# Kernel tuning notes

Hardware: AMD Instinct MI355X
Metric: run time of the kernel (lower is better)

## Reference

```python
"""Two-layer interleaved hybrid decoder trunk (causal).

Layer 0: macaron half-step SwiGLU -> Griffin recurrent block (RG-LRU) -> macaron half-step SwiGLU.
Layer 1: macaron half-step SwiGLU -> LongNet-style mixture of dilated sliding-window attentions
         (QK-norm, shared T5 relative-position bias, groups merged by softmax denominators) -> half-step SwiGLU.
Input  x: (BATCH, SEQ, D_MODEL) float32.  Output: (BATCH, SEQ, D_MODEL).
"""
import math
import jax, jax.numpy as jnp
from jax import lax

D_MODEL = 1024
BATCH = 8
SEQ = 2048
DEPTH = 2

N_MIXERS = 2
N_A_LAYERS = (DEPTH + 1) // 2
N_B_LAYERS = DEPTH // 2
RMS_EPS = 1e-6

D_FF = 2816
FFN_RES = 0.5

D_RNN = 1280
N_RNN_BLOCKS = 10
RNN_BLOCK = D_RNN // N_RNN_BLOCKS
CONV_WIDTH = 4
LRU_C = 8.0

HEAD_DIM = 64
HEADS_PER_GROUP = D_MODEL // HEAD_DIM
DILATION_GROUPS = ((128, 1), (512, 4), (2048, 16))
N_GROUPS = len(DILATION_GROUPS)
N_ATT_HEADS = N_GROUPS * HEADS_PER_GROUP
QKV_WIDTH = 3 * N_ATT_HEADS * HEAD_DIM
ATT_OUT_WIDTH = HEADS_PER_GROUP * HEAD_DIM
N_BUCKETS = 32
MAX_DISTANCE = 2048


def rms_norm(x, g):
    xf = x.astype(jnp.float32)
    y = xf * lax.rsqrt(jnp.mean(xf * xf, axis=-1, keepdims=True) + RMS_EPS)
    return (y * g.astype(jnp.float32)).astype(x.dtype)


def swiglu(x, w_in, w_out):
    gate, up = jnp.split(x @ w_in, 2, axis=-1)
    return (jax.nn.silu(gate) * up) @ w_out


def rglru_mixer(x, w_in, conv_w, conv_b, w_a, b_a, w_x, b_x, lam, w_out):
    B, S, _ = x.shape
    gate, u = jnp.split(x @ w_in, 2, axis=-1)
    up = jnp.pad(u, ((0, 0), (CONV_WIDTH - 1, 0), (0, 0)))
    conv = conv_b
    for k in range(CONV_WIDTH):
        conv = conv + up[:, k:k + S] * conv_w[k]
    uf = conv.astype(jnp.float32)
    ub = uf.reshape(B, S, N_RNN_BLOCKS, RNN_BLOCK)
    r = jax.nn.sigmoid(jnp.einsum('bsnc,ncd->bsnd', ub, w_a.astype(jnp.float32)).reshape(B, S, D_RNN) + b_a.astype(jnp.float32))
    i = jax.nn.sigmoid(jnp.einsum('bsnc,ncd->bsnd', ub, w_x.astype(jnp.float32)).reshape(B, S, D_RNN) + b_x.astype(jnp.float32))
    log_a = -LRU_C * r * jax.nn.softplus(-lam.astype(jnp.float32))
    a = jnp.exp(log_a)
    b = jnp.sqrt(-jnp.expm1(2.0 * log_a)) * (i * uf)

    def combine(left, right):
        a1, b1 = left
        a2, b2 = right
        return a1 * a2, a2 * b1 + b2

    _, h = lax.associative_scan(combine, (a, b), axis=1)
    y = h.astype(x.dtype) * jax.nn.gelu(gate)
    return y @ w_out


def t5_causal_bucket(dist):
    max_exact = N_BUCKETS // 2
    n = jnp.maximum(dist, 0)
    nf = jnp.maximum(n, 1).astype(jnp.float32)
    large = max_exact + (jnp.log(nf / max_exact) / math.log(MAX_DISTANCE / max_exact) * (N_BUCKETS - max_exact)).astype(jnp.int32)
    large = jnp.minimum(large, N_BUCKETS - 1)
    return jnp.where(n < max_exact, n, large)


def dilated_group(q, k, v, bias_tbl, window, dilation):
    B, S, H, Dh = q.shape
    d = dilation
    blk = window // dilation
    span = d * blk
    Sp = ((S + span - 1) // span) * span
    pad = ((0, 0), (0, Sp - S), (0, 0), (0, 0))
    L = Sp // d
    nb = L // blk

    def to_sub(t):
        t = jnp.pad(t, pad).reshape(B, L, d, H, Dh).transpose(0, 2, 1, 3, 4)
        return t.reshape(B, d, nb, blk, H, Dh)

    def with_prev(t):
        prev = jnp.pad(t, ((0, 0), (0, 0), (1, 0), (0, 0), (0, 0), (0, 0)))[:, :, :-1]
        return jnp.concatenate([prev, t], axis=3)

    qs = to_sub(q).astype(jnp.float32)
    ks = with_prev(to_sub(k)).astype(jnp.float32)
    vs = with_prev(to_sub(v))
    scores = jnp.einsum('brnqhc,brnkhc->brnhqk', qs, ks) * (HEAD_DIM ** -0.5)

    qi = jnp.arange(blk)[:, None]
    kj = jnp.arange(2 * blk)[None, :]
    dist = qi - kj + blk
    band = (dist >= 0) & (dist <= blk)
    key_exists = (jnp.arange(nb)[:, None, None] > 0) | (kj[None] >= blk)
    mask = (band[None] & key_exists)[:, None]
    bias = bias_tbl.astype(jnp.float32)[t5_causal_bucket(dist * d)].transpose(2, 0, 1)
    scores = jnp.where(mask, scores + bias, -jnp.inf)
    lse = jax.nn.logsumexp(scores, axis=-1)
    p = jnp.exp(scores - lse[..., None])
    o = jnp.einsum('brnhqk,brnkhc->brnqhc', p, vs.astype(jnp.float32))
    o = o.reshape(B, d, L, H, Dh).transpose(0, 2, 1, 3, 4).reshape(B, Sp, H, Dh)[:, :S]
    lse = lse.transpose(0, 1, 2, 4, 3).reshape(B, d, L, H).transpose(0, 2, 1, 3).reshape(B, Sp, H)[:, :S]
    return o, lse


def dilated_attention(x, w_qkv, q_gain, k_gain, rel_bias, w_o):
    B, S, _ = x.shape
    qkv = (x @ w_qkv).reshape(B, S, 3, N_GROUPS, HEADS_PER_GROUP, HEAD_DIM)
    q = rms_norm(qkv[:, :, 0], q_gain)
    k = rms_norm(qkv[:, :, 1], k_gain)
    v = qkv[:, :, 2]
    outs, lses = [], []
    for g, (window, dilation) in enumerate(DILATION_GROUPS):
        tbl = rel_bias[:, g * HEADS_PER_GROUP:(g + 1) * HEADS_PER_GROUP]
        o, lse = dilated_group(q[:, :, g], k[:, :, g], v[:, :, g], tbl, window, dilation)
        outs.append(o)
        lses.append(lse)
    wts = jax.nn.softmax(jnp.stack(lses, axis=0), axis=0)
    o = jnp.einsum('gbsh,gbshc->bshc', wts, jnp.stack(outs, axis=0))
    return o.reshape(B, S, ATT_OUT_WIDTH).astype(x.dtype) @ w_o


def setup_inputs(seed: int = 0) -> dict:
    key = jax.random.key(seed)
    ks = jax.random.split(key, 24)
    nrm = jax.random.normal
    f32 = jnp.float32
    x = nrm(ks[0], (BATCH, SEQ, D_MODEL), f32)
    norm_g = 1.0 + 0.05 * nrm(ks[1], (DEPTH, 3, D_MODEL), f32)
    ffn_w_in = nrm(ks[2], (DEPTH, 2, D_MODEL, 2 * D_FF), f32) * D_MODEL ** -0.5
    ffn_w_out = nrm(ks[3], (DEPTH, 2, D_FF, D_MODEL), f32) * D_FF ** -0.5
    rnn_w_in = nrm(ks[4], (N_A_LAYERS, D_MODEL, 2 * D_RNN), f32) * D_MODEL ** -0.5
    rnn_conv_w = nrm(ks[5], (N_A_LAYERS, CONV_WIDTH, D_RNN), f32) * CONV_WIDTH ** -0.5
    rnn_conv_b = 0.02 * nrm(ks[6], (N_A_LAYERS, D_RNN), f32)
    rnn_w_a = nrm(ks[7], (N_A_LAYERS, N_RNN_BLOCKS, RNN_BLOCK, RNN_BLOCK), f32) * RNN_BLOCK ** -0.5
    rnn_b_a = 0.02 * nrm(ks[8], (N_A_LAYERS, D_RNN), f32)
    rnn_w_x = nrm(ks[9], (N_A_LAYERS, N_RNN_BLOCKS, RNN_BLOCK, RNN_BLOCK), f32) * RNN_BLOCK ** -0.5
    rnn_b_x = 0.02 * nrm(ks[10], (N_A_LAYERS, D_RNN), f32)
    a_c = jax.random.uniform(ks[11], (N_A_LAYERS, D_RNN), f32, 0.9, 0.999)
    a_base = a_c ** (1.0 / LRU_C)
    rnn_lambda = jnp.log(a_base) - jnp.log1p(-a_base)
    rnn_w_out = nrm(ks[12], (N_A_LAYERS, D_RNN, D_MODEL), f32) * D_RNN ** -0.5
    att_w_qkv = nrm(ks[13], (N_B_LAYERS, D_MODEL, QKV_WIDTH), f32) * D_MODEL ** -0.5
    att_q_gain = 1.0 + 0.05 * nrm(ks[14], (N_B_LAYERS, HEAD_DIM), f32)
    att_k_gain = 1.0 + 0.05 * nrm(ks[15], (N_B_LAYERS, HEAD_DIM), f32)
    att_w_o = nrm(ks[16], (N_B_LAYERS, ATT_OUT_WIDTH, D_MODEL), f32) * ATT_OUT_WIDTH ** -0.5
    rel_bias = 0.5 * nrm(ks[17], (N_BUCKETS, N_ATT_HEADS), f32)
    return {'x': x, 'norm_g': norm_g, 'ffn_w_in': ffn_w_in, 'ffn_w_out': ffn_w_out,
            'rnn_w_in': rnn_w_in, 'rnn_conv_w': rnn_conv_w, 'rnn_conv_b': rnn_conv_b,
            'rnn_w_a': rnn_w_a, 'rnn_b_a': rnn_b_a, 'rnn_w_x': rnn_w_x, 'rnn_b_x': rnn_b_x,
            'rnn_lambda': rnn_lambda, 'rnn_w_out': rnn_w_out,
            'att_w_qkv': att_w_qkv, 'att_q_gain': att_q_gain, 'att_k_gain': att_k_gain,
            'att_w_o': att_w_o, 'rel_bias': rel_bias}


def reference(x, norm_g, ffn_w_in, ffn_w_out, rnn_w_in, rnn_conv_w, rnn_conv_b,
              rnn_w_a, rnn_b_a, rnn_w_x, rnn_b_x, rnn_lambda, rnn_w_out,
              att_w_qkv, att_q_gain, att_k_gain, att_w_o, rel_bias):
    for layer in range(DEPTH):
        g = norm_g[layer]
        x = x + FFN_RES * swiglu(rms_norm(x, g[0]), ffn_w_in[layer, 0], ffn_w_out[layer, 0])
        h = rms_norm(x, g[1])
        j = layer // N_MIXERS
        if layer % N_MIXERS == 0:
            x = x + rglru_mixer(h, rnn_w_in[j], rnn_conv_w[j], rnn_conv_b[j], rnn_w_a[j], rnn_b_a[j],
                                rnn_w_x[j], rnn_b_x[j], rnn_lambda[j], rnn_w_out[j])
        else:
            x = x + dilated_attention(h, att_w_qkv[j], att_q_gain[j], att_k_gain[j], rel_bias, att_w_o[j])
        x = x + FFN_RES * swiglu(rms_norm(x, g[2]), ffn_w_in[layer, 1], ffn_w_out[layer, 1])
    return x
```

## Files before the change

### kernel.hip

```cpp
#include <hip/hip_runtime.h>
#include <cstdio>
#include <cstdint>

#ifndef SINGLE_LAUNCH
#define SINGLE_LAUNCH 1
#define DUP_MASK 0u
#define DUP_N 1
#define DUP_EXTRA_BARRIERS 0
#define DUP_SKIP_EPI 0
#endif

namespace pg8 {
#define PG8_LAS __attribute__((address_space(3)))
typedef unsigned short bf16_t;
typedef short bf16x8 __attribute__((ext_vector_type(8)));
typedef float f32x4 __attribute__((ext_vector_type(4)));
typedef unsigned u32x4 __attribute__((ext_vector_type(4)));
constexpr int BM = 256, BK = 64, HALF = 128, HTB = HALF * BK * 2, STAGE_BYTES = 8 * HTB, NXCD = 8, WGM = 8;

__host__ __device__ __forceinline__ int lds_byte(int r, int c) { return (r >> 3) * 1024 + (r & 7) * 128 + ((((c >> 3) ^ (r & 7)) & 7) << 4) + (c & 7) * 2; }
__host__ __device__ __forceinline__ void stage_rc(int b, int& R, int& C) { const int sidx = b / 1024, w = b % 1024, rowin = w / 128, pch = (w % 128) / 16; R = sidx * 8 + rowin; C = ((pch ^ rowin) & 7) * 8; }
__host__ __device__ __forceinline__ int perm32(int rho) { const int n = rho >> 4, i = rho & 15; return 8 * (i >> 2) + 4 * n + (i & 3); }

struct Unit { int pm, pn; };
struct Gemm { const bf16_t* A; const bf16_t* Bt; int M, N, K; };

struct StaticOrder {
    int nM, nN, nwg, G, c;
    __host__ __device__ void init(int M, int N, int G_, int c_) { nM = M / BM; nN = N / BM; nwg = nM * nN; G = G_; c = c_; }
    __host__ __device__ bool next(int i, Unit& u) const {
        const long L = (long)i * G + c; if (L >= nwg) return false;
        int wgid = (int)L; { const int q = nwg / NXCD, r = nwg % NXCD, xcd = wgid % NXCD, off = wgid / NXCD; wgid = (xcd < r ? xcd * (q + 1) : r * (q + 1) + (xcd - r) * q) + off; }
        const int nig = WGM * nN, gid = wgid / nig, fm = gid * WGM, gsz = (nM - fm) < WGM ? (nM - fm) : WGM;
        u.pm = fm + ((wgid % nig) % gsz); u.pn = (wgid % nig) / gsz; return true;
    }
    __device__ __forceinline__ void a_ready(const Unit&) const {}
    __device__ __forceinline__ void done(const Unit&) const {}
};

__device__ __forceinline__ unsigned cvt_pk_bf16(float lo, float hi) { unsigned r; asm volatile("v_cvt_pk_bf16_f32 %0, %1, %2" : "=v"(r) : "v"(lo), "v"(hi)); return r; }

template <class Epi, class Sched, bool ALIGN_EPI = false, bool SP2 = false>
__device__ __forceinline__ void gemm_phase(PG8_LAS unsigned char* lds, const Gemm g, const Sched& S, const Epi& E) {
    int tid_ = threadIdx.x; asm volatile("" : "+v"(tid_));
    const int tid = tid_, wid = __builtin_amdgcn_readfirstlane(tid >> 6), lane = tid & 63, wr = wid >> 2, wc = wid & 3, fr = lane & 15, fq = lane >> 4;
    const int K = g.K, nt = K / BK;
    unsigned voffA[2], voffB[2];
#pragma unroll
    for (int i = 0; i < 2; ++i) { int R, C; stage_rc(tid * 16 + i * 8192, R, C); const int Rb = Epi::PERM ? ((R & ~31) + perm32(R & 31)) : R;
        voffA[i] = (unsigned)(R * K + C) * 2u; voffB[i] = (unsigned)(Rb * K + C) * 2u; }
    const size_t kstep = (size_t)(BK * 2);
    const size_t hstep = (size_t)HALF * K * 2;
    const size_t tstep = 2 * hstep;
    const unsigned ldsw = (unsigned)wid * 1024u;
    const int aoff = lds_byte(wr * 64 + fr, fq * 8), boff = lds_byte(wc * 32 + fr, fq * 8);
#define PG8_SA(b, h) (((b) * 2 + (h)) * HTB)
#define PG8_SB(b, h) ((4 + (b) * 2 + (h)) * HTB)
#define PG8_STAGE(bufoff, gbase, voff) do { _Pragma("unroll") for (int _i = 0; _i < 2; ++_i) \
        __builtin_amdgcn_global_load_lds((const unsigned*)((const char*)(gbase) + (voff)[_i]), (PG8_LAS unsigned*)(lds + (bufoff) + ldsw + _i * 8192), 16, 0, 0); } while (0)
#define PG8_LDA(dst, b, h) do { _Pragma("unroll") for (int m = 0; m < 4; ++m) _Pragma("unroll") for (int k = 0; k < 2; ++k) dst[m][k] = *(const PG8_LAS bf16x8*)(lds + PG8_SA(b, h) + (aoff ^ (k * 64)) + m * 2048); } while (0)
#define PG8_LDB(dst, b, h) do { _Pragma("unroll") for (int n = 0; n < 2; ++n) _Pragma("unroll") for (int k = 0; k < 2; ++k) dst[n][k] = *(const PG8_LAS bf16x8*)(lds + PG8_SB(b, h) + (boff ^ (k * 64)) + n * 2048); } while (0)
#define PG8_MMA(ai, bj, At, Bt) do { __builtin_amdgcn_s_setprio(1); _Pragma("unroll") for (int m = 0; m < 4; ++m) _Pragma("unroll") for (int n = 0; n < 2; ++n) _Pragma("unroll") for (int k = 0; k < 2; ++k) \
        acc[ai][bj][m][n] = __builtin_amdgcn_mfma_f32_16x16x32_bf16(Bt[n][k], At[m][k], acc[ai][bj][m][n], 0, 0, 0); __builtin_amdgcn_s_setprio(0); } while (0)
#define PG8_WAIT_V(n) asm volatile("s_waitcnt vmcnt(" #n ")" ::: "memory")
#define PG8_WAIT_L(n) asm volatile("s_waitcnt lgkmcnt(" #n ")" ::: "memory")
#define PG8_BAR __builtin_amdgcn_s_barrier()
#define PG8_SCHED __builtin_amdgcn_sched_barrier(0)
    Unit cur, nxt; int ui = 0;
    if (!S.next(0, cur)) return;
    f32x4 acc[2][2][4][2];
#pragma unroll
    for (int a = 0; a < 2; ++a)
#pragma unroll
        for (int b = 0; b < 2; ++b)
#pragma unroll
            for (int m = 0; m < 4; ++m)
#pragma unroll
                for (int n = 0; n < 2; ++n) acc[a][b][m][n] = (f32x4){0.f, 0.f, 0.f, 0.f};
    bf16x8 At[4][2], B0[2][2], B1[2][2];
    const char* cA = (const char*)g.A + (size_t)cur.pm * tstep; const char* cB = (const char*)g.Bt + (size_t)cur.pn * tstep;
    S.a_ready(cur);
    if constexpr (SP2) {
        PG8_STAGE(PG8_SB(0, 0), cB, voffB); PG8_STAGE(PG8_SB(0, 1), cB + hstep, voffB); PG8_STAGE(PG8_SA(0, 0), cA, voffA); PG8_STAGE(PG8_SA(0, 1), cA + hstep, voffA);
        if (wr == 1) PG8_BAR;
        PG8_WAIT_V(2); PG8_BAR;
        PG8_STAGE(PG8_SB(1, 0), cB + kstep, voffB); PG8_STAGE(PG8_SA(1, 0), cA + kstep, voffA); PG8_STAGE(PG8_SB(1, 1), cB + hstep + kstep, voffB);
        PG8_WAIT_V(6); PG8_BAR;
    } else {
        PG8_STAGE(PG8_SB(0, 0), cB, voffB); PG8_STAGE(PG8_SA(0, 0), cA, voffA); PG8_STAGE(PG8_SB(0, 1), cB + hstep, voffB); PG8_STAGE(PG8_SA(0, 1), cA + hstep, voffA);
        if (wr == 1) PG8_BAR;
        PG8_WAIT_V(4); PG8_BAR;
        PG8_STAGE(PG8_SB(1, 0), cB + kstep, voffB); PG8_STAGE(PG8_SA(1, 0), cA + kstep, voffA); PG8_STAGE(PG8_SB(1, 1), cB + hstep + kstep, voffB);
        PG8_WAIT_V(6); PG8_BAR;
    }
    for (;;) {
        const bool has_next = S.next(ui + 1, nxt);
        const char* nA = has_next ? (const char*)g.A + (size_t)nxt.pm * tstep : cA; const char* nB = has_next ? (const char*)g.Bt + (size_t)nxt.pn * tstep : cB;
        for (int t = 0; t < nt; t += 2) {
            const bool last = (t == nt - 2);
            const char* a1 = cA + (size_t)(t + 1) * kstep;
            const char* a2 = last ? nA : cA + (size_t)(t + 2) * kstep; const char* b2 = last ? nB : cB + (size_t)(t + 2) * kstep;
            const char* a3 = a2 + kstep; const char* b3 = b2 + kstep;
            if (last && has_next) S.a_ready(nxt);
            if constexpr (SP2) {
            PG8_LDB(B0, 0, 0); PG8_LDB(B1, 0, 1); PG8_SCHED; PG8_LDA(At, 0, 0); PG8_STAGE(PG8_SA(1, 1), a1 + hstep, voffA);
            PG8_WAIT_V(8); PG8_WAIT_L(0); PG8_BAR; PG8_MMA(0, 0, At, B0); PG8_MMA(0, 1, At, B1); PG8_BAR; PG8_SCHED;
            PG8_LDA(At, 0, 1); PG8_STAGE(PG8_SB(0, 0), b2, voffB); PG8_STAGE(PG8_SB(0, 1), b2 + hstep, voffB); PG8_STAGE(PG8_SA(0, 0), a2, voffA);
            PG8_WAIT_V(8); PG8_WAIT_L(0); PG8_BAR; PG8_MMA(1, 0, At, B0); PG8_MMA(1, 1, At, B1); PG8_BAR; PG8_SCHED;
            PG8_LDB(B0, 1, 0); PG8_LDB(B1, 1, 1); PG8_SCHED; PG8_LDA(At, 1, 0); PG8_STAGE(PG8_SA(0, 1), a2 + hstep, voffA);
            PG8_WAIT_V(8); PG8_WAIT_L(0); PG8_BAR; PG8_MMA(0, 0, At, B0); PG8_MMA(0, 1, At, B1); PG8_BAR; PG8_SCHED;
            PG8_LDA(At, 1, 1); PG8_STAGE(PG8_SB(1, 0), b3, voffB); PG8_STAGE(PG8_SB(1, 1), b3 + hstep, voffB); PG8_STAGE(PG8_SA(1, 0), a3, voffA);
            PG8_WAIT_V(8); PG8_WAIT_L(0); PG8_BAR; PG8_MMA(1, 0, At, B0); PG8_MMA(1, 1, At, B1); PG8_BAR; PG8_SCHED;
            } else {
            PG8_LDB(B0, 0, 0); PG8_SCHED; PG8_LDA(At, 0, 0); PG8_STAGE(PG8_SA(1, 1), a1 + hstep, voffA);
            PG8_WAIT_L(8); PG8_BAR; PG8_WAIT_L(0); PG8_MMA(0, 0, At, B0); PG8_BAR; PG8_SCHED;
            PG8_LDB(B1, 0, 1); PG8_STAGE(PG8_SB(0, 0), b2, voffB);
            PG8_BAR; PG8_WAIT_L(0); PG8_MMA(0, 1, At, B1); PG8_BAR;
            PG8_LDA(At, 0, 1); PG8_STAGE(PG8_SA(0, 0), a2, voffA);
            PG8_BAR; PG8_WAIT_L(0); PG8_MMA(1, 0, At, B0); PG8_BAR; PG8_SCHED;
            PG8_STAGE(PG8_SB(0, 1), b2 + hstep, voffB);
            PG8_WAIT_V(6); PG8_BAR; PG8_MMA(1, 1, At, B1); PG8_BAR;
            PG8_LDB(B0, 1, 0); PG8_SCHED; PG8_LDA(At, 1, 0); PG8_STAGE(PG8_SA(0, 1), a2 + hstep, voffA);
            PG8_WAIT_L(8); PG8_BAR; PG8_WAIT_L(0); PG8_MMA(0, 0, At, B0); PG8_BAR; PG8_SCHED;
            PG8_LDB(B1, 1, 1); PG8_STAGE(PG8_SB(1, 0), b3, voffB);
            PG8_BAR; PG8_WAIT_L(0); PG8_MMA(0, 1, At, B1); PG8_BAR;
            PG8_LDA(At, 1, 1); PG8_STAGE(PG8_SA(1, 0), a3, voffA);
            PG8_BAR; PG8_WAIT_L(0); PG8_MMA(1, 0, At, B0); PG8_BAR; PG8_SCHED;
            PG8_STAGE(PG8_SB(1, 1), b3 + hstep, voffB);
            PG8_WAIT_V(6); PG8_BAR; PG8_MMA(1, 1, At, B1); PG8_BAR;
            }
        }
        if constexpr (ALIGN_EPI) { if (wr == 0) PG8_BAR; }
        E(acc, cur, ui, wr, wc, fr, fq); S.done(cur);
        if (!has_next) break;
#pragma unroll
        for (int a = 0; a < 2; ++a)
#pragma unroll
            for (int b = 0; b < 2; ++b)
#pragma unroll
                for (int m = 0; m < 4; ++m)
#pragma unroll
                    for (int n = 0; n < 2; ++n) acc[a][b][m][n] = (f32x4){0.f, 0.f, 0.f, 0.f};
// ... 469 lines not shown
#pragma unroll
            for (int cb = 0; cb < 2; ++cb)
#pragma unroll
                for (int e = 0; e < 16; ++e) { acc[0][cb][e] = 0.f; acc[1][cb][e] = 0.f; ufa[cb][e] = 0.f; }
            bf16x8v bq[2][4];
#define RM_LDB(S, DST) do { _Pragma("unroll") for (int g_ = 0; g_ < 2; ++g_) _Pragma("unroll") for (int c_ = 0; c_ < 2; ++c_) \
                DST[g_ * 2 + c_] = *(const LAS bf16x8v*)(WBt + g_ * RM_WB_GATE + (32 * c_ + r32) * 272 + (16 * (S) + 8 * hh) * 2); } while (0)
            RM_LDB(0, bq[0]);
#pragma unroll
            for (int s = 0; s < 8; ++s) {
                if (s < 7) RM_LDB(s + 1, bq[(s + 1) & 1]);
#pragma unroll
                for (int gt = 0; gt < 2; ++gt)
#pragma unroll
                    for (int cb = 0; cb < 2; ++cb) acc[gt][cb] = __builtin_amdgcn_mfma_f32_32x32x16_bf16(af[s], bq[s & 1][gt * 2 + cb], acc[gt][cb], 0, 0, 0);
            }
#undef RM_LDB
#pragma unroll
            for (int cb = 0; cb < 2; ++cb)
#pragma unroll
                for (int sp = 0; sp < 2; ++sp) { const bf16x8v asel = half ? af[4 + 2 * cb + sp] : af[2 * cb + sp];
                    ufa[cb] = __builtin_amdgcn_mfma_f32_32x32x16_bf16(asel, idf[sp], ufa[cb], 0, 0, 0); }
#pragma unroll
            for (int cb = 0; cb < 2; ++cb)
#pragma unroll
                for (int e = 0; e < 16; ++e) {
                    const float uf = ufa[cb][e];
                    const float r = fast_sigmoid(acc[0][cb][e] + ba[cb]), ii = fast_sigmoid(acc[1][cb][e] + bx[cb]);
                    const float av = __builtin_amdgcn_exp2f(r * spl[cb]);
                    const float bv = __builtin_amdgcn_sqrtf(fmaxf(1.f - av * av, 0.f)) * (ii * uf);
                    acc[0][cb][e] = av; acc[1][cb][e] = bv;
                }
            float A0[2][4], B0[2][4], A1[2][4], B1[2][4];
            const int par = tile & 1;
#pragma unroll
            for (int cb = 0; cb < 2; ++cb) {
                float Aw = 1.f, Bw = 0.f;
#pragma unroll
                for (int q = 0; q < 4; ++q) {
                    const float a0 = acc[0][cb][4 * q], a1 = acc[0][cb][4 * q + 1], a2 = acc[0][cb][4 * q + 2], a3 = acc[0][cb][4 * q + 3];
                    const float Ag = (a0 * a1) * (a2 * a3);
                    const float Bg = ((acc[1][cb][4 * q] * a1 + acc[1][cb][4 * q + 1]) * a2 + acc[1][cb][4 * q + 2]) * a3 + acc[1][cb][4 * q + 3];
                    const float pA = __shfl_xor(Ag, 32), pB = __shfl_xor(Bg, 32);
                    A0[cb][q] = hh ? pA : Ag; B0[cb][q] = hh ? pB : Bg; A1[cb][q] = hh ? Ag : pA; B1[cb][q] = hh ? Bg : pB;
                    Bw = Bw * A0[cb][q] + B0[cb][q]; Aw *= A0[cb][q]; Bw = Bw * A1[cb][q] + B1[cb][q]; Aw *= A1[cb][q];
                }
                if (hh == 0) { CMP[((par * 2 + 0) * 8 + wave) * 64 + 32 * cb + r32] = Aw; CMP[((par * 2 + 1) * 8 + wave) * 64 + 32 * cb + r32] = Bw; }
            }
            __syncthreads();
#pragma unroll
            for (int cb = 0; cb < 2; ++cb) {
                float h = Ht[cb], hin = 0.f;
#pragma unroll
                for (int v = 0; v < 8; ++v) { const float Av = CMP[((par * 2 + 0) * 8 + v) * 64 + 32 * cb + r32], Bv = CMP[((par * 2 + 1) * 8 + v) * 64 + 32 * cb + r32];
                    hin = (v == wave) ? h : hin; h = Av * h + Bv; }
                Ht[cb] = h;
                float hc = hin;
#pragma unroll
                for (int q = 0; q < 4; ++q) {
                    const float c0 = hc; hc = A0[cb][q] * hc + B0[cb][q]; const float c1 = hc; hc = A1[cb][q] * hc + B1[cb][q];
                    float hv = hh ? c1 : c0;
#pragma unroll
                    for (int i = 0; i < 4; ++i) { const int e = 4 * q + i; hv = acc[0][cb][e] * hv + acc[1][cb][e];
                        const int tl = (e & 3) + 8 * (e >> 2) + 4 * hh;
                        LAS bf16* gp = (LAS bf16*)(wt + tl * 128 + (32 * cb + r32) * 2);
                        *gp = (bf16)f2bf(hv * bf2f(*gp)); }
                }
            }
#pragma unroll
            for (int i = 0; i < 4; ++i) { const v4u w = *(const LAS v4u*)(wt + (8 * i + grow) * 128 + gch * 16);
                *(v4u*)(Y + (unsigned)(((int)tok0 + 8 * i + grow) * DRNN + n * 128 + 64 * half + gch * 8)) = w; }
        }
#undef RM_LOADU
#undef RM_LOADG
    }
    const int nitems = BATCH * NBLK * 2;
    if (C.G > nitems) { if ((int)blockIdx.x >= nitems) convert_mats(C, a, 4, 8, ((int)blockIdx.x - nitems) * NWAVES + wave, (C.G - nitems) * NWAVES); }
    else { __syncthreads(); convert_mats(C, a, 4, 8, (int)blockIdx.x * NWAVES + wave, C.G * NWAVES); }
}
constexpr int AT_EXT = 0, AT_VT = 48 * 192 * 4;
struct AttnUnit { bf16* qbase; const bf16* kres; const bf16* vres; int l0, kb_lo, eoff, g, bh, llin0; };
__device__ __forceinline__ AttnUnit attn_unit(bf16* QKV, int it, int wave) {
    AttnUnit u; const size_t SLAB = (size_t)M * 1024;
    const int g = it >> 10, rem = it & 1023, bh = rem >> 3, chunk = (rem + (it >> 8)) & 7, l2d = 2 * g, L = SEQ >> l2d;
    u.g = g; u.bh = bh; u.llin0 = chunk * 256 + wave * 32; u.l0 = u.llin0 & (L - 1); u.kb_lo = (u.l0 - 128) > 0 ? (u.l0 - 128) : 0; u.eoff = (g * 16 + (bh & 15)) * 192;
    u.qbase = QKV + (size_t)g * SLAB + ((size_t)bh * SEQ + u.llin0) * HD;
    u.kres = u.qbase + 3 * SLAB - (size_t)u.l0 * HD; u.vres = u.qbase + 6 * SLAB - (size_t)u.l0 * HD;
    return u;
}
__device__ __forceinline__ void p_attn(const Ctx& C, const bool dry) {
    bf16* QKV = (bf16*)(C.ws + WS_QKV); float* LSE = (float*)(C.ws + WS_LSE); const float* bt = (const float*)(C.ws + WS_BIAS);
    LAS float* ext = (LAS float*)(C.lds + AT_EXT);
    LAS unsigned char* vt = C.lds + AT_VT + C.wave * 8192; LAS unsigned char* kt = vt + 4096;
    const int lane = C.lane, r32 = lane & 31, hh = lane >> 5, wave = C.wave, tid = C.tid;
    const int crow8 = lane >> 3, cch = lane & 7;
    const int vtr_off = (4 * hh + ((lane & 15) >> 2)) * 64 + ((lane >> 4) & 1) * 32 + (lane & 3) * 8;
    for (int i = tid; i < 48 * 192; i += 512) { const int gh = i / 192, dist = i - gh * 192 - 32; ext[i] = (dist >= 0 && dist <= 128) ? bt[gh * 132 + dist] : -1e30f; }
    __syncthreads();
    const int total = NGRP * BATCH * NHEAD * 8;
    int it = blockIdx.x;
    if (it >= total) return;
    AttnUnit cu = attn_unit(QKV, it, wave), nu = cu;
    v4u qfn[4], kfn[4], vvn[4];
#define AT_LOADKV(U, KB) do { const bf16* kblk_ = (U).kres + (size_t)(KB) * HD; const bf16* vblk_ = (U).vres + (size_t)(KB) * HD; \
        _Pragma("unroll") for (int i_ = 0; i_ < 4; ++i_) { vvn[i_] = *(const v4u*)(vblk_ + (8 * i_ + crow8) * HD + cch * 8); kfn[i_] = *(const v4u*)(kblk_ + (8 * i_ + crow8) * HD + cch * 8); } } while (0)
#define AT_LOADQ(U) do { _Pragma("unroll") for (int i_ = 0; i_ < 4; ++i_) qfn[i_] = *(const v4u*)((U).qbase + (8 * i_ + crow8) * HD + cch * 8); } while (0)
#define AT_TILE2FRAG(RAW, FR) do { _Pragma("unroll") for (int i_ = 0; i_ < 4; ++i_) *(LAS v4u*)(kt + (8 * i_ + crow8) * 128 + ((cch ^ crow8) << 4)) = RAW[i_]; \
        _Pragma("unroll") for (int s_ = 0; s_ < 4; ++s_) FR[s_] = *(const LAS bf16x8v*)(kt + r32 * 128 + (((2 * s_ + hh) ^ (r32 & 7)) << 4)); } while (0)
    AT_LOADQ(cu); AT_LOADKV(cu, cu.l0);
    for (;;) {
        bf16x8v qf[4];
        AT_TILE2FRAG(qfn, qf);
        f32x16 o0, o1;
#pragma unroll
        for (int e = 0; e < 16; ++e) { o0[e] = 0.f; o1[e] = 0.f; }
        float mrow = -1e30f, lsum = 0.f;
        const bool has_next = (it + C.G) < total;
        for (int kb = cu.l0; kb >= cu.kb_lo; kb -= 32) {
            v4u vv[4], kraw[4]; bf16x8v kf[4];
#pragma unroll
            for (int i = 0; i < 4; ++i) { vv[i] = vvn[i]; kraw[i] = kfn[i]; }
            if (kb - 32 >= cu.kb_lo) { AT_LOADKV(cu, kb - 32); }
            else if (has_next) { nu = attn_unit(QKV, it + C.G, wave); AT_LOADQ(nu); AT_LOADKV(nu, nu.l0); }
#pragma unroll
            for (int i = 0; i < 4; ++i) *(LAS v4u*)(vt + (cch >> 2) * 2048 + (8 * i + crow8) * 64 + (cch & 3) * 16) = vv[i];
            AT_TILE2FRAG(kraw, kf);
            f32x16 p;
#pragma unroll
            for (int e = 0; e < 16; ++e) p[e] = 0.f;
#pragma unroll
            for (int s = 0; s < 4; ++s) p = __builtin_amdgcn_mfma_f32_32x32x16_bf16(kf[s], qf[s], p, 0, 0, 0);
            const int eb = cu.eoff + cu.l0 + r32 - kb - 4 * hh + 32;
            float bm = -1e30f;
#pragma unroll
            for (int e = 0; e < 16; ++e) { p[e] += ext[eb - ((e & 3) + 8 * (e >> 2))]; bm = fmaxf(bm, p[e]); }
            bm = fmaxf(bm, __shfl_xor(bm, 32));
            const float mn = fmaxf(mrow, bm), alpha = __builtin_amdgcn_exp2f(mrow - mn); mrow = mn;
            float ps = 0.f;
#pragma unroll
            for (int e = 0; e < 16; ++e) { p[e] = __builtin_amdgcn_exp2f(p[e] - mn); ps += p[e]; }
            lsum = lsum * alpha + ps;
#pragma unroll
            for (int e = 0; e < 16; ++e) { o0[e] *= alpha; o1[e] *= alpha; }
            bf16x8v pf[2];
#pragma unroll
            for (int s = 0; s < 2; ++s) { const float t8[8] = {p[8 * s], p[8 * s + 1], p[8 * s + 2], p[8 * s + 3], p[8 * s + 4], p[8 * s + 5], p[8 * s + 6], p[8 * s + 7]}; pf[s] = pack8(t8); }
#pragma unroll
            for (int s = 0; s < 2; ++s) {
                const v4i16_t a00 = vtr16(vt + 0 * 2048 + (16 * s) * 64 + vtr_off), a01 = vtr16(vt + 0 * 2048 + (16 * s + 8) * 64 + vtr_off);
                const v4i16_t a10 = vtr16(vt + 1 * 2048 + (16 * s) * 64 + vtr_off), a11 = vtr16(vt + 1 * 2048 + (16 * s + 8) * 64 + vtr_off);
                const bf16x8v va0 = (bf16x8v){a00[0], a00[1], a00[2], a00[3], a01[0], a01[1], a01[2], a01[3]};
                const bf16x8v va1 = (bf16x8v){a10[0], a10[1], a10[2], a10[3], a11[0], a11[1], a11[2], a11[3]};
                o0 = __builtin_amdgcn_mfma_f32_32x32x16_bf16(va0, pf[s], o0, 0, 0, 0);
                o1 = __builtin_amdgcn_mfma_f32_32x32x16_bf16(va1, pf[s], o1, 0, 0, 0);
            }
        }
        const float ltot = lsum + __shfl_xor(lsum, 32), inv = 1.f / ltot;
#pragma unroll
        for (int q = 0; q < 4; ++q) {
            v2u w0, w1;
            w0.x = pg8::cvt_pk_bf16(o0[4 * q] * inv, o0[4 * q + 1] * inv); w0.y = pg8::cvt_pk_bf16(o0[4 * q + 2] * inv, o0[4 * q + 3] * inv);
            w1.x = pg8::cvt_pk_bf16(o1[4 * q] * inv, o1[4 * q + 1] * inv); w1.y = pg8::cvt_pk_bf16(o1[4 * q + 2] * inv, o1[4 * q + 3] * inv);
            *(LAS v2u*)(kt + r32 * 128 + ((q ^ (r32 & 7)) << 4) + 8 * hh) = w0; *(LAS v2u*)(kt + r32 * 128 + (((4 + q) ^ (r32 & 7)) << 4) + 8 * hh) = w1;
        }
        if (!dry)
#pragma unroll
        for (int i = 0; i < 4; ++i) { const v4u w = *(const LAS v4u*)(kt + (8 * i + crow8) * 128 + ((cch ^ crow8) << 4)); *(v4u*)(cu.qbase + (8 * i + crow8) * HD + cch * 8) = w; }
        if (hh == 0) { const int l2d = 2 * cu.g, L = SEQ >> l2d, llin = cu.llin0 + r32, rres = llin >> (11 - l2d), l = llin & (L - 1), t = (l << l2d) + rres, row = (cu.bh >> 4) * SEQ + t;
            LSE[((size_t)cu.g * M + row) * 16 + (cu.bh & 15)] = mrow + log2f(ltot); }
        if (!has_next) break;
        it += C.G; cu = nu;
    }
#undef AT_LOADKV
#undef AT_LOADQ
#undef AT_TILE2FRAG
}
__device__ __forceinline__ void p_merge(const Ctx& C, const Args& a) {
    const bf16* QKV = (const bf16*)(C.ws + WS_QKV); const float* LSE = (const float*)(C.ws + WS_LSE); bf16* ATT = (bf16*)(C.ws + WS_ATT);
    for (int idx = blockIdx.x * 512 + C.tid; idx < M * 16 * 8; idx += C.G * 512) {
        const int ch = idx & 7, h = (idx >> 3) & 15, row = idx >> 7, b = row >> 11, t = row & 2047;
        float ls[3], mxl = -INFINITY;
#pragma unroll
        for (int g = 0; g < 3; ++g) { ls[g] = LSE[((size_t)g * M + row) * 16 + h]; mxl = fmaxf(mxl, ls[g]); }
        float acc[8], wsum = 0.f;
#pragma unroll
        for (int e = 0; e < 8; ++e) acc[e] = 0.f;
#pragma unroll
        for (int g = 0; g < 3; ++g) { const float w = exp2f(ls[g] - mxl); wsum += w; const int l2d = 2 * g, rres = t & ((1 << l2d) - 1), l = t >> l2d, L = SEQ >> l2d;
            const v4u v = *(const v4u*)(QKV + (size_t)g * ((size_t)M * 1024) + ((size_t)(b * 16 + h) * SEQ + rres * L + l) * HD + 8 * ch);
            acc[0] += w * bf_lo(v.x); acc[1] += w * bf_hi(v.x); acc[2] += w * bf_lo(v.y); acc[3] += w * bf_hi(v.y); acc[4] += w * bf_lo(v.z); acc[5] += w * bf_hi(v.z); acc[6] += w * bf_lo(v.w); acc[7] += w * bf_hi(v.w); }
        const float inv = 1.f / wsum; v4u o; o.x = pk2(acc[0] * inv, acc[1] * inv); o.y = pk2(acc[2] * inv, acc[3] * inv); o.z = pk2(acc[4] * inv, acc[5] * inv); o.w = pk2(acc[6] * inv, acc[7] * inv);
        *(v4u*)(ATT + (size_t)row * 1024 + h * 64 + 8 * ch) = o;
    }
}

enum { PH_PROLOGUE = 0, PH_FFN_IN_0, PH_FFN_OUT_0, PH_RNN_IN, PH_RNN_MID, PH_RNN_OUT, PH_FFN_IN_1, PH_FFN_OUT_1,
       PH_FFN_IN_2, PH_FFN_OUT_2, PH_QKV, PH_ATTN, PH_MERGE, PH_WO, PH_FFN_IN_3, PH_FFN_OUT_3, NPHASE };

__global__ void __launch_bounds__(NWAVES * 64, 2) fwd_kernel(Args args) {
    extern __shared__ __attribute__((aligned(16))) unsigned char lds_raw[];
    Ctx C; C.lds = (LAS unsigned char*)lds_raw; C.tid = threadIdx.x; C.lane = C.tid & 63; C.wave = __builtin_amdgcn_readfirstlane(C.tid >> 6);
    C.G = gridDim.x; { const int bx = blockIdx.x; C.vcu = (C.G % 8 == 0) ? (bx % 8) * (C.G / 8) + bx / 8 : bx; }
    C.ws = args.ws;
    volatile LAS unsigned* MISC = (volatile LAS unsigned*)(C.lds + MISC_OFF);
    for (int u = C.tid; u < (LDS_BYTES - LDSCTL_OFF) / 4; u += NWAVES * 64) ((LAS unsigned*)(C.lds + LDSCTL_OFF))[u] = 0u;
    __syncthreads();
    unsigned* ctl = (unsigned*)args.ws;
    XcdBarrier bar; bar.bar = ctl + CW_BAR; bar.x = 0; bar.st = nullptr;
    const bool multi = (args.ph_hi - args.ph_lo) > 1;
    if (multi) bar = xcd_barrier_post(ctl + CW_BAR, MISC + 8);
    for (int ph = args.ph_lo; ph < args.ph_hi; ++ph) {
        for (int rep = ((DUP_MASK >> ph) & 1u) ? DUP_N : 0; rep >= 0; --rep) {
        const bool dry = rep > 0;
        { int t_ = threadIdx.x; asm volatile("" : "+v"(t_)); C.tid = t_; C.lane = t_ & 63; }
        unsigned char* ws = args.ws;
        C.ws = ws; float* ssq = (float*)(ws + WS_SSQ); bf16* xb = (bf16*)(ws + WS_XB);
        switch (ph) {
        case PH_PROLOGUE: p_prologue(C, args); break;
        case PH_FFN_IN_0: case PH_FFN_IN_1: case PH_FFN_IN_2: case PH_FFN_IN_3: {
            if (!dry && ph != PH_FFN_IN_3) { const int f = (ph == PH_FFN_IN_0) ? 1 : (ph == PH_FFN_IN_1) ? 8 : 10, l = (ph == PH_FFN_IN_0) ? 4 : (ph == PH_FFN_IN_1) ? 10 : 12; spare_convert(C, args, f, l, (M / 256) * (2 * FF / 256)); }
            const bf16* Bt = (ph == PH_FFN_IN_3) ? (const bf16*)args.out : (const bf16*)(ws + (ph == PH_FFN_IN_0 ? WS_WIN0 : ph == PH_FFN_IN_1 ? WS_WIN1 : WS_WIN2));
            bf16* act = (bf16*)(ws + (ph == PH_FFN_IN_3 ? WS_ACT3 : WS_ACT));
            pg8::Gemm g{xb, Bt, M, 2 * FF, D}; pg8::StaticOrder S; S.init(M, 2 * FF, C.G, (int)blockIdx.x);
            fill_rstd(C.lds, S, ssq, C.tid);
            EpiSwiGLU E{(const LAS float*)(C.lds + RSTD_OFF), act, dry ? DUP_SKIP_EPI : 0};
            pg8::gemm_phase<EpiSwiGLU, pg8::StaticOrder, true, true>(C.lds, g, S, E);
        } break;
        case PH_FFN_OUT_0: case PH_FFN_OUT_1: case PH_FFN_OUT_2: case PH_FFN_OUT_3: case PH_RNN_OUT: case PH_WO: {
            const bf16* A; const bf16* Bt; int K; float scale = 0.5f; const float* xin = args.out;
            if (ph == PH_FFN_OUT_0) { A = (const bf16*)(ws + WS_ACT); Bt = (const bf16*)(ws + WS_WOUT0); K = FF; xin = args.in[I_X]; }
            else if (ph == PH_FFN_OUT_1) { A = (const bf16*)(ws + WS_ACT); Bt = (const bf16*)(ws + WS_WOUT1); K = FF; }
            else if (ph == PH_FFN_OUT_2) { A = (const bf16*)(ws + WS_ACT); Bt = (const bf16*)(ws + WS_WOUT2); K = FF; }
            else if (ph == PH_FFN_OUT_3) { A = (const bf16*)(ws + WS_ACT3); Bt = (const bf16*)(ws + WS_WOUT3); K = FF; }
            else if (ph == PH_RNN_OUT) { A = (const bf16*)(ws + WS_Y); Bt = (const bf16*)(ws + WS_WROUT); K = DRNN; scale = 1.f; }
            else { A = (const bf16*)(ws + WS_ATT); Bt = (const bf16*)(ws + WS_WO); K = D; scale = 1.f; }
            if (dry && ph != PH_FFN_OUT_0) scale = 0.f;
            float* xo = args.out;
#if RESID_BF16
            if (ph != PH_FFN_OUT_0) xin = nullptr;
            if (ph != PH_FFN_OUT_3 || dry) xo = nullptr;
#endif
            pg8::Gemm g{A, Bt, M, D, K}; pg8::StaticOrder S; S.init(M, D, C.G, (int)blockIdx.x);
            EpiRes E{xin, xo, xb, ssq, scale, dry && DUP_SKIP_EPI};
            pg8::gemm_phase<EpiRes, pg8::StaticOrder, false, true>(C.lds, g, S, E);
        } break;
        case PH_RNN_IN: {
            pg8::Gemm g{xb, (const bf16*)(ws + WS_WRIN), M, 2 * DRNN, D}; pg8::StaticOrder S; S.init(M, 2 * DRNN, C.G, (int)blockIdx.x);
            fill_rstd(C.lds, S, ssq, C.tid);
            EpiRnnIn E{(const LAS float*)(C.lds + RSTD_OFF), (bf16*)(ws + WS_G), (bf16*)(ws + WS_U)};
            pg8::gemm_phase<EpiRnnIn, pg8::StaticOrder, true, true>(C.lds, g, S, E);
        } break;
        case PH_RNN_MID: p_rnn_mid(C, args); break;
        case PH_QKV: {
            pg8::Gemm g{xb, (const bf16*)(ws + WS_WQKV), M, NQKV, D}; pg8::StaticOrder S; S.init(M, NQKV, C.G, (int)blockIdx.x);
            if (C.tid < 128) ((LAS float*)(C.lds + GAIN_OFF))[C.tid] = (C.tid < 64) ? args.in[I_QGAIN][C.tid] * (0.125f * LOG2E) : args.in[I_KGAIN][C.tid - 64];
            fill_rstd(C.lds, S, ssq, C.tid);
            EpiQKV E{(const LAS float*)(C.lds + RSTD_OFF), (const LAS float*)(C.lds + GAIN_OFF), (bf16*)(ws + WS_QKV), dry && DUP_SKIP_EPI};
            pg8::gemm_phase<EpiQKV, pg8::StaticOrder, true, true>(C.lds, g, S, E);
        } break;
// ... 33 lines not shown
```

Baseline: 1.687 ms.

## Process two 32-row query blocks per wave in attention to reuse K/V tiles

```diff
diff --git a/kernel.hip b/kernel.hip
--- a/kernel.hip
+++ b/kernel.hip
@@ -45,10 +45,9 @@
     int tid_ = threadIdx.x; asm volatile("" : "+v"(tid_));
     const int tid = tid_, wid = __builtin_amdgcn_readfirstlane(tid >> 6), lane = tid & 63, wr = wid >> 2, wc = wid & 3, fr = lane & 15, fq = lane >> 4;
     const int K = g.K, nt = K / BK;
-    unsigned voffA[2], voffB[2];
-#pragma unroll
-    for (int i = 0; i < 2; ++i) { int R, C; stage_rc(tid * 16 + i * 8192, R, C); const int Rb = Epi::PERM ? ((R & ~31) + perm32(R & 31)) : R;
-        voffA[i] = (unsigned)(R * K + C) * 2u; voffB[i] = (unsigned)(Rb * K + C) * 2u; }
+    unsigned voffA, voffB;
+    { int R, C; stage_rc(tid * 16, R, C); const int Rb = Epi::PERM ? ((R & ~31) + perm32(R & 31)) : R; voffA = (unsigned)(R * K + C) * 2u; voffB = (unsigned)(Rb * K + C) * 2u; }
+    const size_t pstep = (size_t)64 * K * 2;
     const size_t kstep = (size_t)(BK * 2);
     const size_t hstep = (size_t)HALF * K * 2;
     const size_t tstep = 2 * hstep;
@@ -57,7 +56,7 @@
 #define PG8_SA(b, h) (((b) * 2 + (h)) * HTB)
 #define PG8_SB(b, h) ((4 + (b) * 2 + (h)) * HTB)
 #define PG8_STAGE(bufoff, gbase, voff) do { _Pragma("unroll") for (int _i = 0; _i < 2; ++_i) \
-        __builtin_amdgcn_global_load_lds((const unsigned*)((const char*)(gbase) + (voff)[_i]), (PG8_LAS unsigned*)(lds + (bufoff) + ldsw + _i * 8192), 16, 0, 0); } while (0)
+        __builtin_amdgcn_global_load_lds((const unsigned*)((const char*)(gbase) + _i * pstep + (voff)), (PG8_LAS unsigned*)(lds + (bufoff) + ldsw + _i * 8192), 16, 0, 0); } while (0)
 #define PG8_LDA(dst, b, h) do { _Pragma("unroll") for (int m = 0; m < 4; ++m) _Pragma("unroll") for (int k = 0; k < 2; ++k) dst[m][k] = *(const PG8_LAS bf16x8*)(lds + PG8_SA(b, h) + (aoff ^ (k * 64)) + m * 2048); } while (0)
 #define PG8_LDB(dst, b, h) do { _Pragma("unroll") for (int n = 0; n < 2; ++n) _Pragma("unroll") for (int k = 0; k < 2; ++k) dst[n][k] = *(const PG8_LAS bf16x8*)(lds + PG8_SB(b, h) + (boff ^ (k * 64)) + n * 2048); } while (0)
 #define PG8_MMA(ai, bj, At, Bt) do { __builtin_amdgcn_s_setprio(1); _Pragma("unroll") for (int m = 0; m < 4; ++m) _Pragma("unroll") for (int n = 0; n < 2; ++n) _Pragma("unroll") for (int k = 0; k < 2; ++k) \
@@ -693,12 +692,42 @@
 struct AttnUnit { bf16* qbase; const bf16* kres; const bf16* vres; int l0, kb_lo, eoff, g, bh, llin0; };
 __device__ __forceinline__ AttnUnit attn_unit(bf16* QKV, int it, int wave) {
     AttnUnit u; const size_t SLAB = (size_t)M * 1024;
-    const int g = it >> 10, rem = it & 1023, bh = rem >> 3, chunk = (rem + (it >> 8)) & 7, l2d = 2 * g, L = SEQ >> l2d;
-    u.g = g; u.bh = bh; u.llin0 = chunk * 256 + wave * 32; u.l0 = u.llin0 & (L - 1); u.kb_lo = (u.l0 - 128) > 0 ? (u.l0 - 128) : 0; u.eoff = (g * 16 + (bh & 15)) * 192;
+    const int g = it >> 9, rem = it & 511, bh = rem >> 2, c4 = (rem + (it >> 8)) & 3, l2d = 2 * g, L = SEQ >> l2d;
+    u.g = g; u.bh = bh; u.llin0 = c4 * 512 + wave * 64; u.l0 = u.llin0 & (L - 1); u.kb_lo = (u.l0 - 128) > 0 ? (u.l0 - 128) : 0; u.eoff = (g * 16 + (bh & 15)) * 192;
     u.qbase = QKV + (size_t)g * SLAB + ((size_t)bh * SEQ + u.llin0) * HD;
     u.kres = u.qbase + 3 * SLAB - (size_t)u.l0 * HD; u.vres = u.qbase + 6 * SLAB - (size_t)u.l0 * HD;
     return u;
 }
+typedef __bf16 bf16x2n __attribute__((ext_vector_type(2)));
+__device__ __forceinline__ unsigned cvtpk_n(float lo, float hi) { const f32x2 v = {lo, hi}; return __builtin_bit_cast(unsigned, __builtin_convertvector(v, bf16x2n)); }
+#define AT_QBLOCK(QF, O0, O1, MROW, LSUM, EB) do { \
+        f32x16 p_; _Pragma("unroll") for (int e = 0; e < 16; ++e) p_[e] = 0.f; \
+        _Pragma("unroll") for (int s_ = 0; s_ < 4; ++s_) p_ = __builtin_amdgcn_mfma_f32_32x32x16_bf16(kf[s_], QF[s_], p_, 0, 0, 0); \
+        float bm_ = -1e30f; \
+        _Pragma("unroll") for (int e = 0; e < 16; ++e) { p_[e] += ext[(EB) - ((e & 3) + 8 * (e >> 2))]; bm_ = fmaxf(bm_, p_[e]); } \
+        bm_ = fmaxf(bm_, __shfl_xor(bm_, 32)); \
+        const float mn_ = fmaxf(MROW, bm_), alpha_ = __builtin_amdgcn_exp2f(MROW - mn_); MROW = mn_; \
+        float ps_ = 0.f; \
+        _Pragma("unroll") for (int e = 0; e < 16; ++e) { p_[e] = __builtin_amdgcn_exp2f(p_[e] - mn_); ps_ += p_[e]; } \
+        LSUM = LSUM * alpha_ + ps_; \
+        _Pragma("unroll") for (int e = 0; e < 16; ++e) { O0[e] *= alpha_; O1[e] *= alpha_; } \
+        _Pragma("unroll") for (int s_ = 0; s_ < 2; ++s_) { \
+            v4u w_; w_.x = cvtpk_n(p_[8 * s_], p_[8 * s_ + 1]); w_.y = cvtpk_n(p_[8 * s_ + 2], p_[8 * s_ + 3]); w_.z = cvtpk_n(p_[8 * s_ + 4], p_[8 * s_ + 5]); w_.w = cvtpk_n(p_[8 * s_ + 6], p_[8 * s_ + 7]); \
+            const bf16x8v pf_ = __builtin_bit_cast(bf16x8v, w_); \
+            const v4i16_t a00_ = vtr16(vt + (16 * s_) * 64 + vtr_off), a01_ = vtr16(vt + (16 * s_ + 8) * 64 + vtr_off), a10_ = vtr16(vt + 2048 + (16 * s_) * 64 + vtr_off), a11_ = vtr16(vt + 2048 + (16 * s_ + 8) * 64 + vtr_off); \
+            O0 = __builtin_amdgcn_mfma_f32_32x32x16_bf16((bf16x8v){a00_[0], a00_[1], a00_[2], a00_[3], a01_[0], a01_[1], a01_[2], a01_[3]}, pf_, O0, 0, 0, 0); \
+            O1 = __builtin_amdgcn_mfma_f32_32x32x16_bf16((bf16x8v){a10_[0], a10_[1], a10_[2], a10_[3], a11_[0], a11_[1], a11_[2], a11_[3]}, pf_, O1, 0, 0, 0); } \
+    } while (0)
+#define AT_FINISH(O0, O1, MROW, LSUM, QROW0) do { \
+        const float ltot_ = LSUM + __shfl_xor(LSUM, 32), inv_ = 1.f / ltot_; \
+        _Pragma("unroll") for (int q = 0; q < 4; ++q) { v2u w0_, w1_; \
+            w0_.x = cvtpk_n(O0[4 * q] * inv_, O0[4 * q + 1] * inv_); w0_.y = cvtpk_n(O0[4 * q + 2] * inv_, O0[4 * q + 3] * inv_); \
+            w1_.x = cvtpk_n(O1[4 * q] * inv_, O1[4 * q + 1] * inv_); w1_.y = cvtpk_n(O1[4 * q + 2] * inv_, O1[4 * q + 3] * inv_); \
+            *(LAS v2u*)(kt + r32 * 128 + ((q ^ (r32 & 7)) << 4) + 8 * hh) = w0_; *(LAS v2u*)(kt + r32 * 128 + (((4 + q) ^ (r32 & 7)) << 4) + 8 * hh) = w1_; } \
+        if (!dry) { _Pragma("unroll") for (int i = 0; i < 4; ++i) { const v4u w_ = *(const LAS v4u*)(kt + (8 * i + crow8) * 128 + ((cch ^ crow8) << 4)); *(v4u*)(cu.qbase + ((QROW0) + 8 * i + crow8) * HD + cch * 8) = w_; } } \
+        if (hh == 0) { const int l2d_ = 2 * cu.g, L_ = SEQ >> l2d_, llin_ = cu.llin0 + (QROW0) + r32, rres_ = llin_ >> (11 - l2d_), l_ = llin_ & (L_ - 1), t_ = (l_ << l2d_) + rres_, row_ = (cu.bh >> 4) * SEQ + t_; \
+            LSE[((size_t)cu.g * M + row_) * 16 + (cu.bh & 15)] = MROW + log2f(ltot_); } \
+    } while (0)
 __device__ __forceinline__ void p_attn(const Ctx& C, const bool dry) {
     bf16* QKV = (bf16*)(C.ws + WS_QKV); float* LSE = (float*)(C.ws + WS_LSE); const float* bt = (const float*)(C.ws + WS_BIAS);
     LAS float* ext = (LAS float*)(C.lds + AT_EXT);
@@ -708,77 +737,44 @@
     const int vtr_off = (4 * hh + ((lane & 15) >> 2)) * 64 + ((lane >> 4) & 1) * 32 + (lane & 3) * 8;
     for (int i = tid; i < 48 * 192; i += 512) { const int gh = i / 192, dist = i - gh * 192 - 32; ext[i] = (dist >= 0 && dist <= 128) ? bt[gh * 132 + dist] : -1e30f; }
     __syncthreads();
-    const int total = NGRP * BATCH * NHEAD * 8;
+    const int total = NGRP * BATCH * NHEAD * 4;
     int it = blockIdx.x;
     if (it >= total) return;
     AttnUnit cu = attn_unit(QKV, it, wave), nu = cu;
-    v4u qfn[4], kfn[4], vvn[4];
+    v4u kfn[4], vvn[4];
 #define AT_LOADKV(U, KB) do { const bf16* kblk_ = (U).kres + (size_t)(KB) * HD; const bf16* vblk_ = (U).vres + (size_t)(KB) * HD; \
         _Pragma("unroll") for (int i_ = 0; i_ < 4; ++i_) { vvn[i_] = *(const v4u*)(vblk_ + (8 * i_ + crow8) * HD + cch * 8); kfn[i_] = *(const v4u*)(kblk_ + (8 * i_ + crow8) * HD + cch * 8); } } while (0)
-#define AT_LOADQ(U) do { _Pragma("unroll") for (int i_ = 0; i_ < 4; ++i_) qfn[i_] = *(const v4u*)((U).qbase + (8 * i_ + crow8) * HD + cch * 8); } while (0)
-#define AT_TILE2FRAG(RAW, FR) do { _Pragma("unroll") for (int i_ = 0; i_ < 4; ++i_) *(LAS v4u*)(kt + (8 * i_ + crow8) * 128 + ((cch ^ crow8) << 4)) = RAW[i_]; \
+#define AT_LOADQ(U) do { _Pragma("unroll") for (int i_ = 0; i_ < 8; ++i_) qfn[i_] = *(const v4u*)((U).qbase + (8 * i_ + crow8) * HD + cch * 8); } while (0)
+#define AT_TILE2FRAG(RAW, OFS, FR) do { _Pragma("unroll") for (int i_ = 0; i_ < 4; ++i_) *(LAS v4u*)(kt + (8 * i_ + crow8) * 128 + ((cch ^ crow8) << 4)) = RAW[(OFS) + i_]; \
         _Pragma("unroll") for (int s_ = 0; s_ < 4; ++s_) FR[s_] = *(const LAS bf16x8v*)(kt + r32 * 128 + (((2 * s_ + hh) ^ (r32 & 7)) << 4)); } while (0)
-    AT_LOADQ(cu); AT_LOADKV(cu, cu.l0);
+    AT_LOADKV(cu, cu.l0 + 32);
     for (;;) {
-        bf16x8v qf[4];
-        AT_TILE2FRAG(qfn, qf);
-        f32x16 o0, o1;
-#pragma unroll
-        for (int e = 0; e < 16; ++e) { o0[e] = 0.f; o1[e] = 0.f; }
-        float mrow = -1e30f, lsum = 0.f;
+        bf16x8v qfA[4], qfB[4];
+        { v4u qfn[8]; AT_LOADQ(cu); AT_TILE2FRAG(qfn, 0, qfA); AT_TILE2FRAG(qfn, 4, qfB); }
+        f32x16 oA0, oA1, oB0, oB1;
+#pragma unroll
+        for (int e = 0; e < 16; ++e) { oA0[e] = 0.f; oA1[e] = 0.f; oB0[e] = 0.f; oB1[e] = 0.f; }
+        float mA = -1e30f, lA = 0.f, mB = -1e30f, lB = 0.f;
         const bool has_next = (it + C.G) < total;
-        for (int kb = cu.l0; kb >= cu.kb_lo; kb -= 32) {
-            v4u vv[4], kraw[4]; bf16x8v kf[4];
-#pragma unroll
-            for (int i = 0; i < 4; ++i) { vv[i] = vvn[i]; kraw[i] = kfn[i]; }
-            if (kb - 32 >= cu.kb_lo) { AT_LOADKV(cu, kb - 32); }
-            else if (has_next) { nu = attn_unit(QKV, it + C.G, wave); AT_LOADQ(nu); AT_LOADKV(nu, nu.l0); }
-#pragma unroll
-            for (int i = 0; i < 4; ++i) *(LAS v4u*)(vt + (cch >> 2) * 2048 + (8 * i + crow8) * 64 + (cch & 3) * 16) = vv[i];
-            AT_TILE2FRAG(kraw, kf);
-            f32x16 p;
-#pragma unroll
-            for (int e = 0; e < 16; ++e) p[e] = 0.f;
-#pragma unroll
-            for (int s = 0; s < 4; ++s) p = __builtin_amdgcn_mfma_f32_32x32x16_bf16(kf[s], qf[s], p, 0, 0, 0);
-            const int eb = cu.eoff + cu.l0 + r32 - kb - 4 * hh + 32;
-            float bm = -1e30f;
-#pragma unroll
-            for (int e = 0; e < 16; ++e) { p[e] += ext[eb - ((e & 3) + 8 * (e >> 2))]; bm = fmaxf(bm, p[e]); }
-            bm = fmaxf(bm, __shfl_xor(bm, 32));
-            const float mn = fmaxf(mrow, bm), alpha = __builtin_amdgcn_exp2f(mrow - mn); mrow = mn;
-            float ps = 0.f;
-#pragma unroll
-            for (int e = 0; e < 16; ++e) { p[e] = __builtin_amdgcn_exp2f(p[e] - mn); ps += p[e]; }
-            lsum = lsum * alpha + ps;
-#pragma unroll
-            for (int e = 0; e < 16; ++e) { o0[e] *= alpha; o1[e] *= alpha; }
-            bf16x8v pf[2];
-#pragma unroll
-            for (int s = 0; s < 2; ++s) { const float t8[8] = {p[8 * s], p[8 * s + 1], p[8 * s + 2], p[8 * s + 3], p[8 * s + 4], p[8 * s + 5], p[8 * s + 6], p[8 * s + 7]}; pf[s] = pack8(t8); }
-#pragma unroll
-            for (int s = 0; s < 2; ++s) {
-                const v4i16_t a00 = vtr16(vt + 0 * 2048 + (16 * s) * 64 + vtr_off), a01 = vtr16(vt + 0 * 2048 + (16 * s + 8) * 64 + vtr_off);
-                const v4i16_t a10 = vtr16(vt + 1 * 2048 + (16 * s) * 64 + vtr_off), a11 = vtr16(vt + 1 * 2048 + (16 * s + 8) * 64 + vtr_off);
-                const bf16x8v va0 = (bf16x8v){a00[0], a00[1], a00[2], a00[3], a01[0], a01[1], a01[2], a01[3]};
-                const bf16x8v va1 = (bf16x8v){a10[0], a10[1], a10[2], a10[3], a11[0], a11[1], a11[2], a11[3]};
-                o0 = __builtin_amdgcn_mfma_f32_32x32x16_bf16(va0, pf[s], o0, 0, 0, 0);
-                o1 = __builtin_amdgcn_mfma_f32_32x32x16_bf16(va1, pf[s], o1, 0, 0, 0);
-            }
-        }
-        const float ltot = lsum + __shfl_xor(lsum, 32), inv = 1.f / ltot;
-#pragma unroll
-        for (int q = 0; q < 4; ++q) {
-            v2u w0, w1;
-            w0.x = pg8::cvt_pk_bf16(o0[4 * q] * inv, o0[4 * q + 1] * inv); w0.y = pg8::cvt_pk_bf16(o0[4 * q + 2] * inv, o0[4 * q + 3] * inv);
-            w1.x = pg8::cvt_pk_bf16(o1[4 * q] * inv, o1[4 * q + 1] * inv); w1.y = pg8::cvt_pk_bf16(o1[4 * q + 2] * inv, o1[4 * q + 3] * inv);
-            *(LAS v2u*)(kt + r32 * 128 + ((q ^ (r32 & 7)) << 4) + 8 * hh) = w0; *(LAS v2u*)(kt + r32 * 128 + (((4 + q) ^ (r32 & 7)) << 4) + 8 * hh) = w1;
-        }
-        if (!dry)
-#pragma unroll
-        for (int i = 0; i < 4; ++i) { const v4u w = *(const LAS v4u*)(kt + (8 * i + crow8) * 128 + ((cch ^ crow8) << 4)); *(v4u*)(cu.qbase + (8 * i + crow8) * HD + cch * 8) = w; }
-        if (hh == 0) { const int l2d = 2 * cu.g, L = SEQ >> l2d, llin = cu.llin0 + r32, rres = llin >> (11 - l2d), l = llin & (L - 1), t = (l << l2d) + rres, row = (cu.bh >> 4) * SEQ + t;
-            LSE[((size_t)cu.g * M + row) * 16 + (cu.bh & 15)] = mrow + log2f(ltot); }
+#define AT_STEP(KB, USEA, USEB) do { const int kb_ = (KB); \
+            v4u vv[4], kraw[4]; bf16x8v kf[4]; \
+            _Pragma("unroll") for (int i = 0; i < 4; ++i) { vv[i] = vvn[i]; kraw[i] = kfn[i]; } \
+              \
+            if (kb_ - 32 >= cu.kb_lo) { AT_LOADKV(cu, kb_ - 32); } \
+            else if (has_next) { nu = attn_unit(QKV, it + C.G, wave); AT_LOADKV(nu, nu.l0 + 32); } \
+            _Pragma("unroll") for (int i = 0; i < 4; ++i) *(LAS v4u*)(vt + (cch >> 2) * 2048 + (8 * i + crow8) * 64 + (cch & 3) * 16) = vv[i]; \
+            AT_TILE2FRAG(kraw, 0, kf); \
+            const int ebA = cu.eoff + cu.l0 + r32 - kb_ - 4 * hh + 32;            \
+            if (USEB) { AT_QBLOCK(qfB, oB0, oB1, mB, lB, ebA + 32); } \
+            if (USEA) { AT_QBLOCK(qfA, oA0, oA1, mA, lA, ebA); } \
+        } while (0)
+        AT_STEP(cu.l0 + 32, false, true);
+        { const int kb_both_lo = (cu.l0 - 96) > cu.kb_lo ? (cu.l0 - 96) : cu.kb_lo;
+          for (int kb = cu.l0; kb >= kb_both_lo; kb -= 32) AT_STEP(kb, true, true); }
+        if (cu.l0 >= 128) AT_STEP(cu.l0 - 128, true, false);
+#undef AT_STEP
+        AT_FINISH(oA0, oA1, mA, lA, 0);
+        AT_FINISH(oB0, oB1, mB, lB, 32);
         if (!has_next) break;
         it += C.G; cu = nu;
     }
@@ -786,6 +782,8 @@
 #undef AT_LOADQ
 #undef AT_TILE2FRAG
 }
+#undef AT_QBLOCK
+#undef AT_FINISH
 __device__ __forceinline__ void p_merge(const Ctx& C, const Args& a) {
     const bf16* QKV = (const bf16*)(C.ws + WS_QKV); const float* LSE = (const float*)(C.ws + WS_LSE); bf16* ATT = (bf16*)(C.ws + WS_ATT);
     for (int idx = blockIdx.x * 512 + C.tid; idx < M * 16 * 8; idx += C.G * 512) {
```

Measured after the change: 1.682 ms. About the same (-0.3%).
